# Optimization experiments

Measured on AMD Instinct MI355X. Metric: run time of the kernel, lower is better.

Reference implementation:

```python
"""One inference step of a hybrid decoder trunk with parallel head groups (Hymba-style).

Each layer: adaLN(c)-modulated RMSNorm -> ONE combined input projection whose columns
are partitioned into [pool group u (POOL_WIDTH) | retention q | k | v | gate (RET_WIDTH each)].
Mixer A: causal multi-scale pooling over four channel groups (trailing windows 2,4,8,16,
cumulative-sum form, mean minus the token itself, per-group linear map, per-channel scale).
Mixer B: multi-scale retention (per-head decay gamma_h, rotary rotation of q/k,
chunkwise-recurrent form with per-token causal decay mask, per-head group norm, swish gate).
Both outputs are concatenated and sent through ONE output projection, gated residual add.
Then adaLN-modulated RMSNorm -> gated MLP whose gate branch passes a causal depthwise
conv (width 3) before SiLU -> gated residual add. Final RMSNorm.

Inputs:
  x_prompt (BATCH, SEQ, D_MODEL), x_sample (DEC_BATCH, DEC_SEQ, D_MODEL)
  c_prompt (BATCH, D_MODEL), c_sample (DEC_BATCH, D_MODEL)
  state_pool (DEPTH, DEC_BATCH, POOL_BUF, POOL_WIDTH)       last 15 pooling-input rows
  state_ret  (DEPTH, DEC_BATCH, RET_HEADS, RET_HEAD_DIM, RET_HEAD_DIM)  retention matrix state
  state_conv (DEPTH, DEC_BATCH, CONV_W-1, D_FF)             last 2 up-projected gate rows
  weights (leading DEPTH axis except g_final)
Output tuple:
  (y_prompt (BATCH, SEQ, D_MODEL),
   y_sample (DEC_BATCH, DEC_SEQ, D_MODEL),
   new_pool_prompt (DEPTH, BATCH, POOL_BUF, POOL_WIDTH),
   new_ret_prompt  (DEPTH, BATCH, RET_HEADS, RET_HEAD_DIM, RET_HEAD_DIM),
   new_conv_prompt (DEPTH, BATCH, CONV_W-1, D_FF),
   new_pool_sample (DEPTH, DEC_BATCH, POOL_BUF, POOL_WIDTH),
   new_ret_sample  (DEPTH, DEC_BATCH, RET_HEADS, RET_HEAD_DIM, RET_HEAD_DIM),
   new_conv_sample (DEPTH, DEC_BATCH, CONV_W-1, D_FF))
"""
import jax, jax.numpy as jnp
from jax import lax

D_MODEL = 1024
BATCH = 8
SEQ = 2048
DEPTH = 1
DEC_BATCH = 128
DEC_SEQ = 1
PAST_LEN = 16384

MIX_WIDTH = D_MODEL
POOL_WIDTH = MIX_WIDTH // 4
POOL_WINDOWS = (2, 4, 8, 16)
POOL_GROUPS = len(POOL_WINDOWS)
POOL_GROUP_DIM = POOL_WIDTH // POOL_GROUPS
POOL_BUF = max(POOL_WINDOWS) - 1
RET_WIDTH = MIX_WIDTH - POOL_WIDTH
RET_HEAD_DIM = 128
RET_HEADS = RET_WIDTH // RET_HEAD_DIM
RET_CHUNK = 128
ROPE_BASE = 10000.0
D_FF = ((8 * D_MODEL // 3 + 127) // 128) * 128
CONV_W = 3
N_MOD = 6
IN_COLS = POOL_WIDTH + 4 * RET_WIDTH
EPS = 1e-6
F32 = jnp.float32


def rmsnorm(x, g):
    xf = x.astype(F32)
    y = xf * lax.rsqrt(jnp.mean(xf * xf, axis=-1, keepdims=True) + EPS)
    return (y * g.astype(F32)).astype(x.dtype)


def rope(x, pos):
    half = x.shape[-1] // 2
    inv = ROPE_BASE ** (-jnp.arange(half, dtype=F32) / half)
    ang = pos.astype(F32)[:, None] * inv[None, :]
    cos, sin = jnp.cos(ang), jnp.sin(ang)
    x1, x2 = x[..., :half], x[..., half:]
    return jnp.concatenate([x1 * cos - x2 * sin, x1 * sin + x2 * cos], axis=-1)


def ret_log_gammas():
    return jnp.log(1.0 - jnp.exp2(-5.0 - jnp.arange(RET_HEADS, dtype=F32)))


def pool_mix(u_ext, pos0, w_pool, ls_pool):
    B = u_ext.shape[0]
    L = u_ext.shape[1] - POOL_BUF
    uf = u_ext.astype(F32)
    cs = jnp.concatenate([jnp.zeros_like(uf[:, :1]), jnp.cumsum(uf, axis=1)], axis=1)
    hi = POOL_BUF + 1 + jnp.arange(L)
    pos = pos0 + jnp.arange(L)
    u_new = uf[:, POOL_BUF:]
    outs = []
    for g, w in enumerate(POOL_WINDOWS):
        lo_c, hi_c = g * POOL_GROUP_DIM, (g + 1) * POOL_GROUP_DIM
        csg = cs[:, :, lo_c:hi_c]
        s = csg[:, hi] - csg[:, hi - w]
        cnt = jnp.minimum(w, pos + 1).astype(F32)
        outs.append(s / cnt[None, :, None] - u_new[:, :, lo_c:hi_c])
    p = jnp.stack(outs, axis=2)
    y = jnp.einsum('blgc,gcd->blgd', p, w_pool.astype(F32)).reshape(B, L, POOL_WIDTH)
    return y * ls_pool.astype(F32)


def retention(q, k, v, s0):
    B, H, L, d = q.shape
    C = RET_CHUNK if L % RET_CHUNK == 0 else L
    NC = L // C
    lg = ret_log_gammas()
    j = jnp.arange(C, dtype=F32)
    diff = j[:, None] - j[None, :]
    mask = jnp.where(diff >= 0, jnp.exp(lg[:, None, None] * jnp.maximum(diff, 0.0)), 0.0)
    q_dec = jnp.exp(lg[:, None] * (j + 1.0))[None, :, :, None]
    k_dec = jnp.exp(lg[:, None] * (C - 1.0 - j))[None, :, :, None]
    chunk_dec = jnp.exp(lg * C)[None, :, None, None]

    def step(s, qkv):
        qc, kc, vc = qkv
        att = jnp.einsum('bhid,bhjd->bhij', qc, kc) * mask
        o = (jnp.einsum('bhij,bhjd->bhid', att, vc)
             + jnp.einsum('bhik,bhkv->bhiv', qc, s) * q_dec)
        s_new = s * chunk_dec + jnp.einsum('bhjk,bhjv->bhkv', kc * k_dec, vc)
        return s_new, o

    split = lambda t: jnp.moveaxis(t.reshape(B, H, NC, C, d), 2, 0)
    s_fin, o = lax.scan(step, s0, (split(q), split(k), split(v)))
    o = jnp.moveaxis(o, 0, 2).reshape(B, H, L, d)
    return o, s_fin


def block(x, c, pool_prev, ret_prev, conv_prev, pos0,
          g_mix, g_ffn, w_ada, b_ada, w_in, w_pool, ls_pool, w_out,
          w_ffn_in, conv_w, conv_b, w_ffn_out):
    B, L, _ = x.shape
    mod = (jax.nn.silu(c.astype(F32)) @ w_ada + b_ada).reshape(B, N_MOD, 1, D_MODEL)
    sh_m, sc_m, gt_m, sh_f, sc_f, gt_f = (mod[:, i] for i in range(N_MOD))

    h = rmsnorm(x, g_mix) * (1.0 + sc_m) + sh_m
    z = h @ w_in
    P, R = POOL_WIDTH, RET_WIDTH
    u, q, k, v, gate = jnp.split(z, [P, P + R, P + 2 * R, P + 3 * R], axis=-1)

    u_ext = jnp.concatenate([pool_prev.astype(u.dtype), u], axis=1)
    pool_out = pool_mix(u_ext, pos0, w_pool, ls_pool)

    heads = lambda t: t.reshape(B, L, RET_HEADS, RET_HEAD_DIM).transpose(0, 2, 1, 3).astype(F32)
    pos = pos0 + jnp.arange(L)
    qh = rope(heads(q), pos)
    kh = rope(heads(k), pos) * (RET_HEAD_DIM ** -0.5)
    o, s_new = retention(qh, kh, heads(v), ret_prev.astype(F32))
    mu = jnp.mean(o, axis=-1, keepdims=True)
    var = jnp.mean(jnp.square(o - mu), axis=-1, keepdims=True)
    o = ((o - mu) * lax.rsqrt(var + EPS)).transpose(0, 2, 1, 3).reshape(B, L, RET_WIDTH)
    ret_out = jax.nn.silu(gate.astype(F32)) * o

    mix = jnp.concatenate([pool_out, ret_out], axis=-1) @ w_out
    x = x + gt_m * mix

    h = rmsnorm(x, g_ffn) * (1.0 + sc_f) + sh_f
    a, b = jnp.split(h @ w_ffn_in, [D_FF], axis=-1)
    a_ext = jnp.concatenate([conv_prev.astype(a.dtype), a], axis=1)
    acc = a_ext[:, 0:L] * conv_w[0]
    for i in range(1, CONV_W):
        acc = acc + a_ext[:, i:i + L] * conv_w[i]
    f = (jax.nn.silu(acc + conv_b) * b) @ w_ffn_out
    x = x + gt_f * f
    return x, u_ext[:, -POOL_BUF:], s_new, a_ext[:, -(CONV_W - 1):]


def setup_inputs(seed: int = 0) -> dict:
    key = jax.random.key(seed)
    ks = jax.random.split(key, 24)
    n = lambda k, s, scale: jax.random.normal(k, s, F32) * scale
    return {
        "x_prompt": n(ks[0], (BATCH, SEQ, D_MODEL), 1.0),
        "x_sample": n(ks[1], (DEC_BATCH, DEC_SEQ, D_MODEL), 1.0),
        "c_prompt": n(ks[2], (BATCH, D_MODEL), 1.0),
        "c_sample": n(ks[3], (DEC_BATCH, D_MODEL), 1.0),
        "state_pool": n(ks[4], (DEPTH, DEC_BATCH, POOL_BUF, POOL_WIDTH), 1.0),
        "state_ret": n(ks[5], (DEPTH, DEC_BATCH, RET_HEADS, RET_HEAD_DIM, RET_HEAD_DIM), 0.5),
        "state_conv": n(ks[6], (DEPTH, DEC_BATCH, CONV_W - 1, D_FF), 1.0),
        "g_mix": 1.0 + n(ks[7], (DEPTH, D_MODEL), 0.05),
        "g_ffn": 1.0 + n(ks[8], (DEPTH, D_MODEL), 0.05),
        "w_ada": n(ks[9], (DEPTH, D_MODEL, N_MOD * D_MODEL), 0.5 * D_MODEL ** -0.5),
        "b_ada": n(ks[10], (DEPTH, N_MOD * D_MODEL), 0.01),
        "w_in": n(ks[11], (DEPTH, D_MODEL, IN_COLS), D_MODEL ** -0.5),
        "w_pool": n(ks[12], (DEPTH, POOL_GROUPS, POOL_GROUP_DIM, POOL_GROUP_DIM), POOL_GROUP_DIM ** -0.5),
        "ls_pool": 1.0 + n(ks[13], (DEPTH, POOL_WIDTH), 0.1),
        "w_out": n(ks[14], (DEPTH, MIX_WIDTH, D_MODEL), MIX_WIDTH ** -0.5),
        "w_ffn_in": n(ks[15], (DEPTH, D_MODEL, 2 * D_FF), D_MODEL ** -0.5),
        "conv_w": n(ks[16], (DEPTH, CONV_W, D_FF), CONV_W ** -0.5),
        "conv_b": n(ks[17], (DEPTH, D_FF), 0.01),
        "w_ffn_out": n(ks[18], (DEPTH, D_FF, D_MODEL), D_FF ** -0.5),
        "g_final": 1.0 + n(ks[19], (D_MODEL,), 0.05),
    }


def reference(x_prompt, x_sample, c_prompt, c_sample, state_pool, state_ret, state_conv,
              g_mix, g_ffn, w_ada, b_ada, w_in, w_pool, ls_pool, w_out,
              w_ffn_in, conv_w, conv_b, w_ffn_out, g_final):
    yp, ys = x_prompt, x_sample
    bp = x_prompt.shape[0]
    pp_pool, pp_ret, pp_conv, sp_pool, sp_ret, sp_conv = [], [], [], [], [], []
    for l in range(DEPTH):
        params = (g_mix[l], g_ffn[l], w_ada[l], b_ada[l], w_in[l], w_pool[l], ls_pool[l],
                  w_out[l], w_ffn_in[l], conv_w[l], conv_b[l], w_ffn_out[l])
        yp, a1, a2, a3 = block(yp, c_prompt,
                               jnp.zeros((bp, POOL_BUF, POOL_WIDTH), x_prompt.dtype),
                               jnp.zeros((bp, RET_HEADS, RET_HEAD_DIM, RET_HEAD_DIM), F32),
                               jnp.zeros((bp, CONV_W - 1, D_FF), x_prompt.dtype),
                               0, *params)
        ys, b1, b2, b3 = block(ys, c_sample, state_pool[l], state_ret[l], state_conv[l],
                               PAST_LEN, *params)
        pp_pool.append(a1); pp_ret.append(a2); pp_conv.append(a3)
        sp_pool.append(b1); sp_ret.append(b2); sp_conv.append(b3)
    yp = rmsnorm(yp, g_final)
    ys = rmsnorm(ys, g_final)
    return (yp, ys, jnp.stack(pp_pool), jnp.stack(pp_ret), jnp.stack(pp_conv),
            jnp.stack(sp_pool), jnp.stack(sp_ret), jnp.stack(sp_conv))
```

## Files before the change

kernel.hip:

```cpp
#include <hip/hip_runtime.h>
#include <hip/hip_cooperative_groups.h>
#include <cstdio>
#include <cstdint>
namespace cg = cooperative_groups;

#ifndef MK_MULTI_LAUNCH
#define MK_MULTI_LAUNCH 0
#endif
#ifndef MK_XCD_BARRIER
#define MK_XCD_BARRIER 1
#endif

namespace pg8 {
#define PG8_LAS __attribute__((address_space(3)))
typedef unsigned short bf16_t;
typedef short bf16x8 __attribute__((ext_vector_type(8)));
typedef float f32x4 __attribute__((ext_vector_type(4)));
typedef unsigned u32x4 __attribute__((ext_vector_type(4)));
constexpr int BM = 256, BK = 64, HALF = 128, HTB = HALF * BK * 2  , STAGE_BYTES = 8 * HTB, NXCD = 8, WGM = 8;

__host__ __device__ __forceinline__ int lds_byte(int r, int c) { const int st = (r >> 4) * 2 + (c >> 5), rr = r & 15, cc = c & 31, ob = rr * 64 + cc * 2; return st * 1024 + (ob ^ (((ob >> 9) & 1) << 5)); }
__host__ __device__ __forceinline__ void stage_rc(int b, int& R, int& C) { const int st = b / 1024, sb = b % 1024, swz = sb ^ (((sb >> 9) & 1) << 5); R = (st >> 1) * 16 + swz / 64; C = (st & 1) * 32 + (swz % 64) / 2; }
__host__ __device__ __forceinline__ int perm32(int rho) { const int n = rho >> 4, i = rho & 15; return 8 * (i >> 2) + 4 * n + (i & 3); }

// ... 317 lines not shown
                    if (region == 0) {
                        const int c0 = 128 * h + p0;
                        *(u32x2*)(U + (size_t)r * PW + c0) = (u32x2){pk2(v0[0], v0[1]), pk2(v0[2], v0[3])};
                        *(u32x2*)(U + (size_t)r * PW + c0 + 64) = (u32x2){pk2(v1[0], v1[1]), pk2(v1[2], v1[3])};
                        if (samp) { float* o = out + O_PS + ((size_t)bs * 15 + 14) * PW + c0; *(f32x4*)o = v0; *(f32x4*)(o + 64) = v1; }
                        else if (t >= SEQ - 15) { float* o = out + O_PP + ((size_t)b * 15 + (t - (SEQ - 15))) * PW + c0; *(f32x4*)o = v0; *(f32x4*)(o + 64) = v1; }
                    } else if (region == 1 || region == 2) {
                        const float* cs = rope + (size_t)(samp ? SEQ : t) * 128 + p0;
                        const f32x4 c4 = *(const f32x4*)cs, s4 = *(const f32x4*)(cs + 64);
                        f32x4 o1 = v0 * c4 - v1 * s4, o2 = v0 * s4 + v1 * c4;
                        if (region == 2) { o1 = o1 * 0.08838834764831845f; o2 = o2 * 0.08838834764831845f; }
                        bf16_t* dst = (region == 1 ? Q : Kb) + (size_t)r * RW + h * HD + p0;
                        *(u32x2*)dst = (u32x2){pk2(o1[0], o1[1]), pk2(o1[2], o1[3])};
                        *(u32x2*)(dst + 64) = (u32x2){pk2(o2[0], o2[1]), pk2(o2[2], o2[3])};
                        if (region == 2 && !samp) {
                            const float kd = exp2f((float)(127 - (t & 127)) * lg);
                            bf16_t* kt = KT + ((size_t)(b * NH + h) * HD + p0) * SEQ + t;
#pragma unroll
                            for (int e = 0; e < 4; ++e) { kt[(size_t)e * SEQ] = (bf16_t)f2bf(o1[e] * kd); kt[(size_t)(64 + e) * SEQ] = (bf16_t)f2bf(o2[e] * kd); }
                        }
                    } else if (region == 3) {
                        if (samp) { float* o = VS + (size_t)bs * RW + h * HD + p0; *(f32x4*)o = v0; *(f32x4*)(o + 64) = v1; }
                        else {
                            bf16_t* vt = VT + ((size_t)(b * NH + h) * HD + p0) * SEQ + t;
#pragma unroll
                            for (int e = 0; e < 4; ++e) { vt[(size_t)e * SEQ] = (bf16_t)f2bf(v0[e]); vt[(size_t)(64 + e) * SEQ] = (bf16_t)f2bf(v1[e]); }
                        }
                    } else {
                        bf16_t* dst = GATE + (size_t)r * RW + h * HD + p0;
                        *(u32x2*)dst = (u32x2){pk2(silu_f(v0[0]), silu_f(v0[1])), pk2(silu_f(v0[2]), silu_f(v0[3]))};
                        *(u32x2*)(dst + 64) = (u32x2){pk2(silu_f(v1[0]), silu_f(v1[1])), pk2(silu_f(v1[2]), silu_f(v1[3]))};
                    }
                }
        }
    }
};
struct EpiRes {
    static constexpr bool PERM = false, AFTER_DRAIN = false;
    const float *xp, *xs; const float* mod; int gate_i; float* outy; int from_out;
    __device__ __forceinline__ void operator()(const f32x4 (&acc)[2][2][4][2], const pg8::Unit& u, int wr, int wc, int fr, int fq) const {
#pragma unroll
        for (int ai = 0; ai < 2; ++ai)
#pragma unroll
            for (int m = 0; m < 4; ++m) {
                const int r = u.pm * 256 + ai * 128 + wr * 64 + m * 16 + fr;
                if (r >= MR) continue;
                const int nb = r < MP ? (r >> 11) : BP + (r - MP);
                const float* base = from_out ? outy + (size_t)r * D : (r < MP ? xp + (size_t)r * D : xs + (size_t)(r - MP) * D);
                const float* gp = mod + (size_t)nb * NMODC + gate_i * D;
#pragma unroll
                for (int bj = 0; bj < 2; ++bj)
#pragma unroll
                    for (int n = 0; n < 2; ++n) {
                        const int c = u.pn * 256 + bj * 128 + wc * 32 + n * 16 + fq * 4;
                        const f32x4 bv = *(const f32x4*)(base + c), gv = *(const f32x4*)(gp + c);
                        *(f32x4*)(outy + (size_t)r * D + c) = bv + gv * acc[ai][bj][m][n];
                    }
            }
    }
};
struct EpiFfn {
    static constexpr bool PERM = false, AFTER_DRAIN = false;
    bf16_t* Gb; float *AT, *AH, *BH; const float *cw, *cb, *sconv; float* out; LAS float* tail;
    __device__ __forceinline__ void operator()(const f32x4 (&acc)[2][2][4][2], const pg8::Unit& u, int wr, int wc, int fr, int fq) const {
        asm volatile("" : "+v"(fr), "+v"(fq));
        const int lane = fq * 16 + fr, pm = u.pm;
        int ca[2];
#pragma unroll
        for (int n = 0; n < 2; ++n) ca[n] = 128 * u.pn + 32 * wc + 16 * n + 4 * fq;
        if (pm == MP / 256) {
#pragma unroll
            for (int m = 0; m < 4; ++m)
#pragma unroll
                for (int n = 0; n < 2; ++n) {
                    const int bs = wr * 64 + m * 16 + fr;
                    const f32x4 a = acc[0][0][m][n], bb = acc[0][1][m][n];
                    const f32x4 s0 = *(const f32x4*)(sconv + ((size_t)bs * 2 + 0) * DFF + ca[n]), s1 = *(const f32x4*)(sconv + ((size_t)bs * 2 + 1) * DFF + ca[n]);
                    const f32x4 w0 = *(const f32x4*)(cw + ca[n]), w1 = *(const f32x4*)(cw + DFF + ca[n]), w2 = *(const f32x4*)(cw + 2 * DFF + ca[n]), cbv = *(const f32x4*)(cb + ca[n]);
                    const f32x4 cv = w0 * s0 + w1 * s1 + w2 * a + cbv;
                    f32x4 g;
#pragma unroll
                    for (int e = 0; e < 4; ++e) g[e] = silu_f(cv[e]) * bb[e];
                    *(u32x2*)(Gb + (size_t)(MP + bs) * DFF + ca[n]) = (u32x2){pk2(g[0], g[1]), pk2(g[2], g[3])};
                    *(f32x4*)(out + O_CS + ((size_t)bs * 2 + 0) * DFF + ca[n]) = s1;
                    *(f32x4*)(out + O_CS + ((size_t)bs * 2 + 1) * DFF + ca[n]) = a;
                }
            return;
        }
        if (fr >= 14) {
#pragma unroll
            for (int ai = 0; ai < 2; ++ai)
#pragma unroll
                for (int n = 0; n < 2; ++n) {
                    const f32x4 v = acc[ai][0][3][n];
                    *(LAS f32x4*)(tail + (((ai * 2 + wr) * 4 + wc) * 2 + (fr - 14)) * 32 + 16 * n + 4 * fq) = v;
                    if (ai == 1 && wr == 1) {
                        *(f32x4*)(AT + ((size_t)pm * 2 + (fr - 14)) * DFF + ca[n]) = v;
                        if ((pm & 7) == 7) *(f32x4*)(out + O_CP + ((size_t)(pm >> 3) * 2 + (fr - 14)) * DFF + ca[n]) = v;
                    }
                }
        }
        LDS_SYNC();
#pragma unroll
        for (int n = 0; n < 2; ++n) {
            const int can = 128 * u.pn + 32 * wc + 16 * n + 4 * fq;
            const f32x4 w0 = *(const f32x4*)(cw + can), w1 = *(const f32x4*)(cw + DFF + can), w2 = *(const f32x4*)(cw + 2 * DFF + can), cbv = *(const f32x4*)(cb + can);
#pragma unroll
            for (int ai = 0; ai < 2; ++ai) {
                const int s = ai * 2 + wr;
                f32x4 prev = (f32x4){0.f, 0.f, 0.f, 0.f};
                if (s > 0 && fr >= 14) prev = *(const LAS f32x4*)(tail + ((((s - 1) * 4) + wc) * 2 + (fr - 14)) * 32 + 16 * n + 4 * fq);
#pragma unroll
                for (int m = 0; m < 4; ++m) {
                    const int r = pm * 256 + ai * 128 + wr * 64 + m * 16 + fr;
                    const bool top = (s == 0 && m == 0 && fr < 2 && (pm & 7) != 0);
                    const f32x4 cur = acc[ai][0][m][n], bb = acc[ai][1][m][n];
                    f32x4 g;
#pragma unroll
                    for (int e = 0; e < 4; ++e) {
                        const float c1 = __shfl(cur[e], lane - 1), c2 = __shfl(cur[e], lane - 2), q1 = __shfl(prev[e], lane + 15), q2 = __shfl(prev[e], lane + 14);
                        const float a1 = fr >= 1 ? c1 : q1, a2 = fr >= 2 ? c2 : q2;
                        g[e] = silu_f(w0[e] * a2 + w1[e] * a1 + w2[e] * cur[e] + cbv[e]) * bb[e];
                    }
                    if (top) { *(f32x4*)(AH + ((size_t)pm * 2 + fr) * DFF + can) = cur; *(f32x4*)(BH + ((size_t)pm * 2 + fr) * DFF + can) = bb; }
                    else *(u32x2*)(Gb + (size_t)r * DFF + can) = (u32x2){pk2(g[0], g[1]), pk2(g[2], g[3])};
                    prev = cur;
                    asm volatile("" ::: "memory");
                }
            }
        }
    }
};

__device__ __forceinline__ void pool_matvec(LAS float* pbuf, int ntok, int row0, const float* w_pool, const float* ls_pool, bf16_t* MIX) {
    const int tid = threadIdx.x, d = tid & 63, g = (tid >> 6) & 3, half = tid >> 8;
    float wc[64];
#pragma unroll
    for (int c = 0; c < 64; ++c) wc[c] = w_pool[(size_t)(g * 64 + c) * 64 + d];
    const float ls = ls_pool[g * 64 + d];
    const int per = ntok >> 1;
    for (int tt = half * per; tt < (half + 1) * per; ++tt) {
        const LAS f32x4* pp = (const LAS f32x4*)(pbuf + tt * 256 + g * 64);
        float y = 0.f;
#pragma unroll
        for (int c4 = 0; c4 < 16; ++c4) { const f32x4 p4 = pp[c4]; y += p4[0] * wc[4 * c4] + p4[1] * wc[4 * c4 + 1] + p4[2] * wc[4 * c4 + 2] + p4[3] * wc[4 * c4 + 3]; }
        MIX[(size_t)(row0 + tt) * D + g * 64 + d] = (bf16_t)f2bf(y * ls);
    }
}

__device__ __forceinline__ void phase3(LAS unsigned char* lds, int G, const bf16_t* U, const bf16_t* Q, const bf16_t* Kb, const bf16_t* KT, const bf16_t* VT, const bf16_t* GATE,
                                       const float* VS, const float* state_pool, const float* state_ret, const float* w_pool, const float* ls_pool,
                                       bf16_t* SPREV, bf16_t* MIX, float* out) {
    const int tid = threadIdx.x, lane = tid & 63, w = __builtin_amdgcn_readfirstlane(tid >> 6), fr = lane & 15, fq = lane >> 4;
    constexpr int N_SCAN = NBH * 4, N_SRET = BS * NH, N_POOLP = MP / 32, N_POOLS = BS / 8;
    constexpr int NIT = N_SCAN + N_SRET + N_POOLP + N_POOLS;
    for (int it = blockIdx.x; it < NIT; it += G) {
        if (it < N_SCAN) {
            const int bh = it >> 2, dv0 = 32 * (it & 3), h = bh % NH;
            const float gC = exp2f(128.f * lg2_gamma(h));
            const bf16_t* vt = VT + ((size_t)bh * HD + dv0 + fr) * SEQ + fq * 8;
            const bf16_t* kt = KT + ((size_t)bh * HD + 16 * w + fr) * SEQ + fq * 8;
            f32x4 acc[2]; acc[0] = (f32x4){0.f, 0.f, 0.f, 0.f}; acc[1] = acc[0];
            bf16x8 A[2][4], B[4];
#pragma unroll
            for (int ks = 0; ks < 4; ++ks) { B[ks] = *(const bf16x8*)(kt + ks * 32); A[0][ks] = *(const bf16x8*)(vt + ks * 32); A[1][ks] = *(const bf16x8*)(vt + (size_t)16 * SEQ + ks * 32); }
#pragma unroll 1
            for (int c = 0; c < NCH; ++c) {
                bf16_t* sp = SPREV + (((size_t)bh * NCH + c) * HD + dv0 + 4 * fq) * HD + 16 * w + fr;
#pragma unroll
                for (int mt = 0; mt < 2; ++mt)
#pragma unroll
                    for (int j = 0; j < 4; ++j) sp[(size_t)(16 * mt + j) * HD] = (bf16_t)f2bf(acc[mt][j]);
                bf16x8 A2[2][4], B2[4];
                const int cn = c + 1 < NCH ? c + 1 : c;
#pragma unroll
                for (int ks = 0; ks < 4; ++ks) { B2[ks] = *(const bf16x8*)(kt + cn * 128 + ks * 32); A2[0][ks] = *(const bf16x8*)(vt + cn * 128 + ks * 32); A2[1][ks] = *(const bf16x8*)(vt + (size_t)16 * SEQ + cn * 128 + ks * 32); }
                acc[0] = acc[0] * gC; acc[1] = acc[1] * gC;
#pragma unroll
                for (int ks = 0; ks < 4; ++ks) { acc[0] = mfma16(A[0][ks], B[ks], acc[0]); acc[1] = mfma16(A[1][ks], B[ks], acc[1]); }
#pragma unroll
                for (int ks = 0; ks < 4; ++ks) { B[ks] = B2[ks]; A[0][ks] = A2[0][ks]; A[1][ks] = A2[1][ks]; }
            }
            float* o = out + O_RP + ((size_t)bh * HD + 16 * w + fr) * HD + dv0 + 4 * fq;
            *(f32x4*)o = acc[0]; *(f32x4*)(o + 16) = acc[1];
        } else if (it < N_SCAN + N_SRET) {
            const int id = it - N_SCAN, bs = id / NH, h = id % NH, row = MP + bs;
            const float gam = 1.0f - exp2f(-5.0f - (float)h);
            LAS float* red = (LAS float*)lds;
            LAS float* qv = red + 16 * 128;
            if (tid < 256) { const int i = tid & 127; qv[tid] = bf2f((tid < 128 ? Q : Kb)[(size_t)row * RW + h * HD + i]); }
            LDS_SYNC();
            const int dkg = tid >> 5, c4 = tid & 31;
            const f32x4 v4 = *(const f32x4*)(VS + (size_t)bs * RW + h * HD + 4 * c4);
            const float* s0 = state_ret + (((size_t)bs * NH + h) * HD + dkg * 8) * HD + 4 * c4;
            float* sn = out + O_RS + (((size_t)bs * NH + h) * HD + dkg * 8) * HD + 4 * c4;
            f32x4 part = (f32x4){0.f, 0.f, 0.f, 0.f};
#pragma unroll
            for (int i = 0; i < 8; ++i) {
                const f32x4 s = *(const f32x4*)(s0 + (size_t)i * HD);
                const float qd = qv[dkg * 8 + i], kd = qv[128 + dkg * 8 + i];
                part = part + s * qd;
                *(f32x4*)(sn + (size_t)i * HD) = s * gam + v4 * kd;
            }
            *(LAS f32x4*)(red + dkg * 128 + 4 * c4) = part;
            LDS_SYNC();
            if (w == 0) {
                float qk = 0.f;
#pragma unroll
                for (int i = 0; i < 2; ++i) qk += qv[lane + 64 * i] * qv[128 + lane + 64 * i];
                qk = wave_sum(qk);
                float o[2], s1 = 0.f;
#pragma unroll
                for (int i = 0; i < 2; ++i) { const int dv = lane + 64 * i; float a = 0.f;
#pragma unroll
                    for (int g = 0; g < 16; ++g) a += red[g * 128 + dv];
                    o[i] = qk * VS[(size_t)bs * RW + h * HD + dv] + gam * a; s1 += o[i]; }
                const float mu = wave_sum(s1) * (1.f / HD);
                float s2 = 0.f;
#pragma unroll
                for (int i = 0; i < 2; ++i) { o[i] -= mu; s2 += o[i] * o[i]; }
                const float rstd = rsqrtf(wave_sum(s2) * (1.f / HD) + EPS);
#pragma unroll
                for (int i = 0; i < 2; ++i) { const int dv = lane + 64 * i;
                    MIX[(size_t)row * D + PW + h * HD + dv] = (bf16_t)f2bf(o[i] * rstd * bf2f(GATE[(size_t)row * RW + h * HD + dv])); }
            }
            LDS_SYNC();
        } else if (it < N_SCAN + N_SRET + N_POOLP) {
            const int tile = it - N_SCAN - N_SRET, r0 = tile * 32, t0 = r0 & (SEQ - 1);
            LAS float* ub = (LAS float*)lds;
            LAS float* pb = ub + 47 * 256;
            for (int idx = tid; idx < 47 * 256; idx += 512) { const int rr = idx >> 8, ch = idx & 255, t = t0 - 15 + rr;
                ub[idx] = t >= 0 ? bf2f(U[(size_t)(r0 - 15 + rr) * PW + ch]) : 0.f; }
            LDS_SYNC();
            { const int ch = tid & 255, g = ch >> 6, wn = 2 << g;
#pragma unroll 1
              for (int i = 0; i < 16; ++i) { const int tt = (tid >> 8) * 16 + i; float s = 0.f;
                  for (int k = 0; k < wn; ++k) s += ub[(15 + tt - k) * 256 + ch];
                  const int cnt = min(wn, t0 + tt + 1);
                  pb[tt * 256 + ch] = s / (float)cnt - ub[(15 + tt) * 256 + ch]; } }
            LDS_SYNC();
            pool_matvec(pb, 32, r0, w_pool, ls_pool, MIX);
            LDS_SYNC();
        } else {
            const int s0i = (it - N_SCAN - N_SRET - N_POOLP) * 8;
            LAS float* pb = (LAS float*)lds;
            { const int ch = tid & 255, g = ch >> 6, wn = 2 << g;
#pragma unroll 1
              for (int i = 0; i < 4; ++i) { const int sidx = (tid >> 8) * 4 + i, bs = s0i + sidx;
                  const float un = bf2f(U[(size_t)(MP + bs) * PW + ch]); float s = un;
                  for (int j = 0; j < 15; ++j) { const float hv = state_pool[((size_t)bs * 15 + j) * PW + ch];
                      if (j >= 16 - wn) s += hv;
                      if (j >= 1) out[O_PS + ((size_t)bs * 15 + j - 1) * PW + ch] = hv; }
                  pb[sidx * 256 + ch] = s / (float)wn - un; } }
            LDS_SYNC();
            pool_matvec(pb, 8, MP + s0i, w_pool, ls_pool, MIX);
            LDS_SYNC();
        }
    }
}

constexpr int RT_STRIDE = 272, RT_TILE = 128 * RT_STRIDE;
__device__ __forceinline__ bf16x8 rt_frag(const LAS unsigned char* tile, int row, int kel) { return *(const LAS bf16x8*)(tile + row * RT_STRIDE + kel * 2); }
__device__ __forceinline__ void phase4(LAS unsigned char* lds, int G, const bf16_t* Q, const bf16_t* Kb, const bf16_t* VT, const bf16_t* SPREV, const bf16_t* GATE, bf16_t* MIX) {
    const int tid = threadIdx.x, lane = tid & 63, w = __builtin_amdgcn_readfirstlane(tid >> 6), wr = w >> 2, wc = w & 3, fr = lane & 15, fq = lane >> 4;
    LAS unsigned char* Tq = lds; LAS unsigned char* Tk = lds + RT_TILE; LAS unsigned char* Tv = lds + 2 * RT_TILE; LAS unsigned char* Ts = lds + 3 * RT_TILE;
    LAS float* red1 = (LAS float*)(lds + 4 * RT_TILE); LAS float* red2 = red1 + 512;
    for (int it = blockIdx.x; it < NBH * NCH; it += G) {
        const int bh = it / NCH, c = it % NCH, b = bh / NH, h = bh % NH;
        int lf = lane; asm volatile("" : "+v"(lf));
        const int fr = lf & 15, fq = lf >> 4;
        const float lg = lg2_gamma(h);
        const size_t row0 = (size_t)b * SEQ + c * 128;
#pragma unroll
        for (int i = 0; i < 4; ++i) {
            const int idx = tid + 512 * i, row = idx >> 4, ch = idx & 15;
            const u32x4 vq = *(const u32x4*)(Q + (row0 + row) * RW + h * HD + ch * 8);
            const u32x4 vk = *(const u32x4*)(Kb + (row0 + row) * RW + h * HD + ch * 8);
            const u32x4 vv = *(const u32x4*)(VT + ((size_t)bh * HD + row) * SEQ + c * 128 + ch * 8);
            const u32x4 vs = *(const u32x4*)(SPREV + (((size_t)bh * NCH + c) * HD + row) * HD + ch * 8);
            *(LAS u32x4*)(Tq + row * RT_STRIDE + ch * 16) = vq; *(LAS u32x4*)(Tk + row * RT_STRIDE + ch * 16) = vk;
            *(LAS u32x4*)(Tv + row * RT_STRIDE + ch * 16) = vv; *(LAS u32x4*)(Ts + row * RT_STRIDE + ch * 16) = vs;
        }
        BLOCK_SYNC();
        f32x4 sa[4][2], o[4][2];
#pragma unroll
        for (int mt = 0; mt < 4; ++mt)
#pragma unroll
            for (int nt = 0; nt < 2; ++nt) { sa[mt][nt] = (f32x4){0.f, 0.f, 0.f, 0.f}; o[mt][nt] = sa[mt][nt]; }
#pragma unroll 1
        for (int ks = 0; ks < 4; ++ks) {
            bf16x8 a[4], bk[2], bs[2];
#pragma unroll
            for (int mt = 0; mt < 4; ++mt) a[mt] = rt_frag(Tq, 64 * wr + 16 * mt + fr, ks * 32 + fq * 8);
#pragma unroll
            for (int nt = 0; nt < 2; ++nt) { bk[nt] = rt_frag(Tk, 32 * wc + 16 * nt + fr, ks * 32 + fq * 8); bs[nt] = rt_frag(Ts, 32 * wc + 16 * nt + fr, ks * 32 + fq * 8); }
#pragma unroll
            for (int mt = 0; mt < 4; ++mt)
#pragma unroll
                for (int nt = 0; nt < 2; ++nt) { sa[mt][nt] = mfma16(a[mt], bk[nt], sa[mt][nt]); o[mt][nt] = mfma16(a[mt], bs[nt], o[mt][nt]); }
        }
        LDS_SYNC();
#pragma unroll
        for (int mt = 0; mt < 4; ++mt)
#pragma unroll
            for (int j = 0; j < 4; ++j) {
                const int i = 64 * wr + 16 * mt + 4 * fq + j;
                const float qd = exp2f((float)(i + 1) * lg);
#pragma unroll
                for (int nt = 0; nt < 2; ++nt) {
                    const int jj = 32 * wc + 16 * nt + fr, dl = i - jj;
                    const float mv = dl >= 0 ? sa[mt][nt][j] * exp2f((float)dl * lg) : 0.f;
                    *(LAS bf16_t*)(Tk + i * RT_STRIDE + jj * 2) = (bf16_t)f2bf(mv);
                    o[mt][nt][j] *= qd;
                }
                asm volatile("" ::: "memory");
            }
        LDS_SYNC();
#pragma unroll 1
        for (int ks = 0; ks < 4; ++ks) {
            if (32 * ks > 64 * wr + 63) continue;
            bf16x8 a[4], bv[2];
#pragma unroll
            for (int mt = 0; mt < 4; ++mt) a[mt] = rt_frag(Tk, 64 * wr + 16 * mt + fr, ks * 32 + fq * 8);
#pragma unroll
            for (int nt = 0; nt < 2; ++nt) bv[nt] = rt_frag(Tv, 32 * wc + 16 * nt + fr, ks * 32 + fq * 8);
#pragma unroll
            for (int mt = 0; mt < 4; ++mt)
#pragma unroll
                for (int nt = 0; nt < 2; ++nt) o[mt][nt] = mfma16(a[mt], bv[nt], o[mt][nt]);
        }
#pragma unroll
        for (int mt = 0; mt < 4; ++mt)
#pragma unroll
            for (int j = 0; j < 4; ++j) {
                float s = o[mt][0][j] + o[mt][1][j];
                s += __shfl_xor(s, 1); s += __shfl_xor(s, 2); s += __shfl_xor(s, 4); s += __shfl_xor(s, 8);
                if (fr == 0) red1[(64 * wr + 16 * mt + 4 * fq + j) * 4 + wc] = s;
            }
        LDS_SYNC();
#pragma unroll
        for (int mt = 0; mt < 4; ++mt)
#pragma unroll
            for (int j = 0; j < 4; ++j) {
                const int i = 64 * wr + 16 * mt + 4 * fq + j;
                const f32x4 rs = *(const LAS f32x4*)(red1 + i * 4);
                const float mu = ((rs[0] + rs[1]) + (rs[2] + rs[3])) * (1.f / HD);
                o[mt][0][j] -= mu; o[mt][1][j] -= mu;
                float s = o[mt][0][j] * o[mt][0][j] + o[mt][1][j] * o[mt][1][j];
                s += __shfl_xor(s, 1); s += __shfl_xor(s, 2); s += __shfl_xor(s, 4); s += __shfl_xor(s, 8);
                if (fr == 0) red2[i * 4 + wc] = s;
            }
        LDS_SYNC();
#pragma unroll
        for (int mt = 0; mt < 4; ++mt)
#pragma unroll
            for (int j = 0; j < 4; ++j) {
                const int i = 64 * wr + 16 * mt + 4 * fq + j;
                const f32x4 rs = *(const LAS f32x4*)(red2 + i * 4);
                const float rstd = rsqrtf(((rs[0] + rs[1]) + (rs[2] + rs[3])) * (1.f / HD) + EPS);
#pragma unroll
                for (int nt = 0; nt < 2; ++nt) {
                    const int dv = 32 * wc + 16 * nt + fr;
                    const float gt = bf2f(GATE[(row0 + i) * RW + h * HD + dv]);
                    MIX[(row0 + i) * D + PW + h * HD + dv] = (bf16_t)f2bf(o[mt][nt][j] * rstd * gt);
                }
                asm volatile("" ::: "memory");
            }
        BLOCK_SYNC();
    }
}

__device__ __forceinline__ void phase_fix(int G, const float* AT, const float* AH, const float* BH, const float* cw, const float* cb, bf16_t* Gb) {
    const int total = 64 * 2 * DFF;
    for (int idx = blockIdx.x * 512 + threadIdx.x; idx < total; idx += G * 512) {
        const int pm = idx / (2 * DFF), rem = idx % (2 * DFF), rr = rem / DFF, c = rem % DFF;
        if ((pm & 7) == 0) continue;
        const float a_m1 = rr == 0 ? AT[((size_t)(pm - 1) * 2 + 1) * DFF + c] : AH[((size_t)pm * 2 + 0) * DFF + c];
        const float a_m2 = rr == 0 ? AT[((size_t)(pm - 1) * 2 + 0) * DFF + c] : AT[((size_t)(pm - 1) * 2 + 1) * DFF + c];
        const float a0 = AH[((size_t)pm * 2 + rr) * DFF + c], bb = BH[((size_t)pm * 2 + rr) * DFF + c];
        const float cv = cw[c] * a_m2 + cw[DFF + c] * a_m1 + cw[2 * DFF + c] * a0 + cb[c];
        Gb[((size_t)pm * 256 + rr) * DFF + c] = (bf16_t)f2bf(silu_f(cv) * bb);
    }
}

#define XB_TMO      128
#define XB_XCNT(j)  (256  + 64 * (j))
#define XB_XSUB(j)  (1280 + 64 * (j))
#define XB_XGEN(j)  (2304 + 64 * (j))
#define XB_TOP      3328
#define XB_TOPGEN   3392
#define XCD_BAR_WORDS 3456
#define XB_SPIN_CAP (1u << 18)

__device__ __forceinline__ unsigned xb_ld(unsigned* p)              { return __hip_atomic_load(p, __ATOMIC_RELAXED, __HIP_MEMORY_SCOPE_AGENT); }
__device__ __forceinline__ unsigned xb_add(unsigned* p, unsigned v) { return __hip_atomic_fetch_add(p, v, __ATOMIC_RELAXED, __HIP_MEMORY_SCOPE_AGENT); }
__device__ __forceinline__ unsigned xb_xcc_id() { return (unsigned)__builtin_amdgcn_s_getreg((3 << 11) | 20) & 0xFu; }
#define XB_SPIN(cond, bar) do { unsigned _sp = 0; while (cond) { __builtin_amdgcn_s_sleep(1); \
    if ((++_sp & 255u) == 0u) { if (xb_ld(&(bar)[XB_TMO])) break; if (_sp > XB_SPIN_CAP) { atomicAdd(&(bar)[XB_TMO], 1u); break; } } } } while (0)

struct XcdBarrier {
    unsigned* bar; unsigned x;
    volatile LAS unsigned* st;
};

__device__ __forceinline__ XcdBarrier xcd_barrier_post(unsigned* bar, volatile LAS unsigned* st) {
    XcdBarrier b; b.bar = bar; b.x = xb_xcc_id(); b.st = st;
    if (threadIdx.x == 0) (void)xb_add(&bar[XB_XCNT(b.x)], 1u);
    return b;
}
__device__ __forceinline__ void xcd_barrier_complete(unsigned* bar, unsigned x, unsigned& nloc, unsigned& nx) {
    const unsigned G = gridDim.x * gridDim.y * gridDim.z;
    unsigned sum, cnt, mine, sp = 0u;
    for (;;) {
        sum = 0u; cnt = 0u; mine = 0u;
#pragma unroll
        for (unsigned j = 0; j < 16; ++j) { const unsigned c = xb_ld(&bar[XB_XCNT(j)]); sum += c; cnt += (c > 0u) ? 1u : 0u; mine = (j == x) ? c : mine; }
        if (sum == G) break;
        __builtin_amdgcn_s_sleep(1);
        if ((++sp & 255u) == 0u) { if (xb_ld(&bar[XB_TMO])) break; if (sp > XB_SPIN_CAP) { atomicAdd(&bar[XB_TMO], 1u); break; } }
    }
    nloc = mine > 0u ? mine : 1u; nx = cnt > 0u ? cnt : 1u;
}

__device__ __forceinline__ void xcd_barrier(const XcdBarrier& b) {
    asm volatile("s_waitcnt vmcnt(0)" ::: "memory");
    __syncthreads();
    if (threadIdx.x == 0) {
        unsigned* bar = b.bar;
        __builtin_amdgcn_s_waitcnt(0);
        unsigned nloc = b.st[0], nx = b.st[1];
        if (nloc == 0u) { xcd_barrier_complete(bar, b.x, nloc, nx); b.st[0] = nloc; b.st[1] = nx; }
        const unsigned old = xb_add(&bar[XB_XSUB(b.x)], 1u);
        const unsigned gen = old / nloc;
        if (old + 1u == (gen + 1u) * nloc) {
            __builtin_amdgcn_fence(__ATOMIC_RELEASE, "agent");
            asm volatile("s_waitcnt vmcnt(0)" ::: "memory");
            const unsigned og = xb_add(&bar[XB_TOP], 1u);
            const unsigned tg = og / nx;
            if (og + 1u == (tg + 1u) * nx) xb_add(&bar[XB_TOPGEN], 1u);
            else XB_SPIN(xb_ld(&bar[XB_TOPGEN]) == tg, bar);
            __builtin_amdgcn_fence(__ATOMIC_ACQUIRE, "agent");
            xb_add(&bar[XB_XGEN(b.x)], 1u);
            asm volatile("s_waitcnt vmcnt(0)" ::: "memory");
        } else {
            XB_SPIN(xb_ld(&bar[XB_XGEN(b.x)]) == gen, bar);
            __builtin_amdgcn_fence(__ATOMIC_ACQUIRE, "agent");
            asm volatile("s_waitcnt vmcnt(0)" ::: "memory");
        }
    }
    __syncthreads();
}


struct Args { const float* in[20]; float* out; unsigned char* ws; int ph_lo, ph_hi; };
__global__ void __launch_bounds__(512, 2) hymba_fwd(Args args) {
    extern __shared__ __attribute__((aligned(16))) unsigned char lds_raw[];
    LAS unsigned char* lds = (LAS unsigned char*)lds_raw;
    cg::grid_group grid = cg::this_grid();
    const int G = gridDim.x;
    unsigned char* ws = args.ws; float* out = args.out;
    const float *x_p = args.in[0], *x_s = args.in[1], *c_p = args.in[2], *c_s = args.in[3], *st_pool = args.in[4], *st_ret = args.in[5], *st_conv = args.in[6],
                *g_mix = args.in[7], *g_ffn = args.in[8], *w_ada = args.in[9], *b_ada = args.in[10], *w_in = args.in[11], *w_pool = args.in[12], *ls_pool = args.in[13],
                *w_out = args.in[14], *w_fi = args.in[15], *conv_w = args.in[16], *conv_b = args.in[17], *w_fo = args.in[18], *g_fin = args.in[19];
    float* mod = (float*)(ws + WS_MOD); float* rope = (float*)(ws + WS_ROPE); float* VS = (float*)(ws + WS_VS);
    bf16_t *WTin = (bf16_t*)(ws + WS_WIN), *WTout = (bf16_t*)(ws + WS_WOUT), *WTfi = (bf16_t*)(ws + WS_WFI), *WTfo = (bf16_t*)(ws + WS_WFO);
    float *AT = (float*)(ws + WS_HALO), *AH = AT + HALO_N, *BH = AH + HALO_N;
    bf16_t *RA = (bf16_t*)(ws + WS_RA), *RB = (bf16_t*)(ws + WS_RB), *Ub = (bf16_t*)(ws + WS_U), *GATE = (bf16_t*)(ws + WS_GATE), *Qb = (bf16_t*)(ws + WS_Q), *Kb = (bf16_t*)(ws + WS_K),
           *KT = (bf16_t*)(ws + WS_KT), *VT = (bf16_t*)(ws + WS_VT), *Gb = (bf16_t*)(ws + WS_G);
    bf16_t* SPREV = (bf16_t*)(out + O_YP);
    const int lo = args.ph_lo, hi = args.ph_hi;
#if MK_XCD_BARRIER && !MK_MULTI_LAUNCH
    volatile LAS unsigned* bst = (volatile LAS unsigned*)(lds + LDS_BYTES - 64);
    if (threadIdx.x < 4) bst[threadIdx.x] = 0u;
    __syncthreads();
    XcdBarrier xbar = xcd_barrier_post((unsigned*)(ws + WS_CTL), bst);
#endif
#ifndef PH_MASK
#define PH_MASK 0x7ff
#endif
#define IN(k) (((PH_MASK >> (k)) & 1) && lo <= (k) && (k) < hi)
#if MK_XCD_BARRIER && !MK_MULTI_LAUNCH
#define SEAM(k) do { if (IN(k) && IN((k) + 1)) { if ((k) == 0) grid.sync(); else xcd_barrier(xbar); } } while (0)
#else
#define SEAM(k) do { if (IN(k) && IN((k) + 1)) { grid.sync(); } } while (0)
#endif

    if (IN(0)) phase0(lds, G, c_p, c_s, w_ada, b_ada, w_in, w_out, w_fi, w_fo, mod, rope, WTin, WTout, WTfi, WTfo);
    SEAM(0);
    if (IN(1)) norm_phase<0>(G, x_p, x_s, g_mix, mod, 0, 1, RA, nullptr);
    SEAM(1);
    if (IN(2)) {
        pg8::Gemm g{RA, WTin, MPAD, INC, D}; pg8::StaticOrder S; S.init(MPAD, INC, G, (int)blockIdx.x);
        EpiIn E{Ub, Qb, Kb, KT, VT, GATE, VS, rope, out};
        pg8::gemm_phase<EpiIn, pg8::StaticOrder, true, true>(lds, g, S, E);
    }
    SEAM(2);
    if (IN(3)) phase3(lds, G, Ub, Qb, Kb, KT, VT, GATE, VS, st_pool, st_ret, w_pool, ls_pool, SPREV, RB, out);
    SEAM(3);
    if (IN(4)) phase4(lds, G, Qb, Kb, VT, SPREV, GATE, RB);
    SEAM(4);
    if (IN(5)) {
        pg8::Gemm g{RB, WTout, MPAD, D, D}; pg8::StaticOrder S; S.init(MPAD, D, G, (int)blockIdx.x);
        EpiRes E{x_p, x_s, mod, 2, out + O_YP, 0};
        pg8::gemm_phase<EpiRes, pg8::StaticOrder, true, true>(lds, g, S, E);
    }
    SEAM(5);
    if (IN(6)) norm_phase<1>(G, nullptr, nullptr, g_ffn, mod, 3, 4, RA, out + O_YP);
    SEAM(6);
    if (IN(7)) {
        pg8::Gemm g{RA, WTfi, MPAD, NFF, D}; pg8::StaticOrder S; S.init(MPAD, NFF, G, (int)blockIdx.x);
        EpiFfn E{Gb, AT, AH, BH, conv_w, conv_b, st_conv, out, (LAS float*)(lds + LDS_X)};
        pg8::gemm_phase<EpiFfn, pg8::StaticOrder, true, true>(lds, g, S, E);
    }
    SEAM(7);
    if (IN(8)) phase_fix(G, AT, AH, BH, conv_w, conv_b, Gb);
    SEAM(8);
    if (IN(9)) {
        pg8::Gemm g{Gb, WTfo, MPAD, D, DFF}; pg8::StaticOrder S; S.init(MPAD, D, G, (int)blockIdx.x);
        EpiRes E{nullptr, nullptr, mod, 5, out + O_YP, 1};
        pg8::gemm_phase<EpiRes, pg8::StaticOrder, true, true>(lds, g, S, E);
    }
    SEAM(9);
    if (IN(10)) norm_phase<2>(G, nullptr, nullptr, g_fin, nullptr, 0, 0, nullptr, out + O_YP);
#undef IN
#undef SEAM
}

extern "C" void kernel_launch(void* const* d_in, const int* in_sizes, int n_in, void* d_out, int out_size, void* d_ws, size_t ws_size, hipStream_t stream) {
    static int grid = 0;
    if (grid == 0) {
        if (n_in != 20 || (size_t)out_size != O_END || ws_size < WS_END) { fprintf(stderr, "kernel_launch: unexpected problem shape (n_in %d, out %d, ws %zu)\n", n_in, out_size, ws_size); grid = -1; return; }
        int dev = 0, cus = 0, per_cu = 0;
        (void)hipGetDevice(&dev); (void)hipDeviceGetAttribute(&cus, hipDeviceAttributeMultiprocessorCount, dev);
        if (hipFuncSetAttribute((const void*)hymba_fwd, hipFuncAttributeMaxDynamicSharedMemorySize, LDS_BYTES) != hipSuccess) { fprintf(stderr, "kernel_launch: hipFuncSetAttribute failed\n"); grid = -1; return; }
        if (hipOccupancyMaxActiveBlocksPerMultiprocessor(&per_cu, (const void*)hymba_fwd, 512, LDS_BYTES) != hipSuccess || per_cu < 1) per_cu = 1;
        (void)hipGetLastError();
        grid = cus * per_cu;
        if (grid <= 0) grid = 256;
    }
    if (grid < 0) return;
    Args a{};
    for (int i = 0; i < 20; ++i) a.in[i] = (const float*)d_in[i];
    a.out = (float*)d_out; a.ws = (unsigned char*)d_ws;
#if MK_MULTI_LAUNCH
    for (int ph = 0; ph < NPHASE; ++ph) { a.ph_lo = ph; a.ph_hi = ph + 1; hipLaunchKernelGGL(hymba_fwd, dim3(grid), dim3(512), LDS_BYTES, stream, a); }
#else
    a.ph_lo = 0; a.ph_hi = NPHASE;
#if MK_XCD_BARRIER
    (void)hipMemsetAsync((char*)d_ws + WS_CTL, 0, 16384, stream);
#endif
    void* kargs[] = {&a};
    hipError_t e = hipLaunchCooperativeKernel((const void*)hymba_fwd, dim3(grid), dim3(512), kargs, LDS_BYTES, stream);
    if (e != hipSuccess) fprintf(stderr, "kernel_launch: cooperative launch failed: %s (grid %d)\n", hipGetErrorString(e), grid);
#endif
}
```

Measured before the change: 1.004 ms.

## Parallelize retention state scan and split sample-row projections out of GEMM phases

The retention inter-chunk state scan now runs as twice as many work items. Each item computes per-chunk K^T V products with MFMA in parallel across waves, stages them in LDS, then does a cheap serial decay-accumulate over chunks, instead of one long serial MFMA chain per item. The 128 decode-sample rows of the two output-side projections are removed from the padded GEMM phases (M shrinks from MPAD to MP). They are instead computed by small split-K MFMA items that fill idle slots in the retention phase and the conv-fix phase. A PROBE_REP macro for repeating a phase is also added, and the first seam's grid.sync condition changes, which alters barrier semantics and could affect ordering.

Result: faster. 944.7 us (-5.9%).

```diff
diff --git a/kernel.hip b/kernel.hip
--- a/kernel.hip
+++ b/kernel.hip
@@ -493,37 +493,55 @@
                                        const float* VS, const float* state_pool, const float* state_ret, const float* w_pool, const float* ls_pool,
                                        bf16_t* SPREV, bf16_t* MIX, float* out) {
     const int tid = threadIdx.x, lane = tid & 63, w = __builtin_amdgcn_readfirstlane(tid >> 6), fr = lane & 15, fq = lane >> 4;
-    constexpr int N_SCAN = NBH * 4, N_SRET = BS * NH, N_POOLP = MP / 32, N_POOLS = BS / 8;
+    constexpr int N_SCAN = NBH * 8, N_SRET = BS * NH, N_POOLP = MP / 32, N_POOLS = BS / 8;
     constexpr int NIT = N_SCAN + N_SRET + N_POOLP + N_POOLS;
     for (int it = blockIdx.x; it < NIT; it += G) {
         if (it < N_SCAN) {
-            const int bh = it >> 2, dv0 = 32 * (it & 3), h = bh % NH;
+            const int bh = it >> 3, dv0 = 32 * ((it >> 1) & 3), dk0 = 64 * (it & 1), h = bh % NH;
+            int lf = lane; asm volatile("" : "+v"(lf));
+            const int fr = lf & 15, fq = lf >> 4;
             const float gC = exp2f(128.f * lg2_gamma(h));
-            const bf16_t* vt = VT + ((size_t)bh * HD + dv0 + fr) * SEQ + fq * 8;
-            const bf16_t* kt = KT + ((size_t)bh * HD + 16 * w + fr) * SEQ + fq * 8;
-            f32x4 acc[2]; acc[0] = (f32x4){0.f, 0.f, 0.f, 0.f}; acc[1] = acc[0];
-            bf16x8 A[2][4], B[4];
-#pragma unroll
-            for (int ks = 0; ks < 4; ++ks) { B[ks] = *(const bf16x8*)(kt + ks * 32); A[0][ks] = *(const bf16x8*)(vt + ks * 32); A[1][ks] = *(const bf16x8*)(vt + (size_t)16 * SEQ + ks * 32); }
-#pragma unroll 1
-            for (int c = 0; c < NCH; ++c) {
-                bf16_t* sp = SPREV + (((size_t)bh * NCH + c) * HD + dv0 + 4 * fq) * HD + 16 * w + fr;
+            LAS float* kv = (LAS float*)lds;
+            const bf16_t* vt = VT + ((size_t)bh * HD + dv0 + fr) * SEQ + (2 * w) * 128 + fq * 8;
+            const bf16_t* kt = KT + ((size_t)bh * HD + dk0 + fr) * SEQ + (2 * w) * 128 + fq * 8;
+            bf16x8 Af[2][2][4];
+#pragma unroll
+            for (int ci = 0; ci < 2; ++ci)
 #pragma unroll
                 for (int mt = 0; mt < 2; ++mt)
 #pragma unroll
-                    for (int j = 0; j < 4; ++j) sp[(size_t)(16 * mt + j) * HD] = (bf16_t)f2bf(acc[mt][j]);
-                bf16x8 A2[2][4], B2[4];
-                const int cn = c + 1 < NCH ? c + 1 : c;
-#pragma unroll
-                for (int ks = 0; ks < 4; ++ks) { B2[ks] = *(const bf16x8*)(kt + cn * 128 + ks * 32); A2[0][ks] = *(const bf16x8*)(vt + cn * 128 + ks * 32); A2[1][ks] = *(const bf16x8*)(vt + (size_t)16 * SEQ + cn * 128 + ks * 32); }
-                acc[0] = acc[0] * gC; acc[1] = acc[1] * gC;
-#pragma unroll
-                for (int ks = 0; ks < 4; ++ks) { acc[0] = mfma16(A[0][ks], B[ks], acc[0]); acc[1] = mfma16(A[1][ks], B[ks], acc[1]); }
-#pragma unroll
-                for (int ks = 0; ks < 4; ++ks) { B[ks] = B2[ks]; A[0][ks] = A2[0][ks]; A[1][ks] = A2[1][ks]; }
-            }
-            float* o = out + O_RP + ((size_t)bh * HD + 16 * w + fr) * HD + dv0 + 4 * fq;
-            *(f32x4*)o = acc[0]; *(f32x4*)(o + 16) = acc[1];
+                    for (int ks = 0; ks < 4; ++ks) Af[ci][mt][ks] = *(const bf16x8*)(vt + (size_t)(16 * mt) * SEQ + ci * 128 + ks * 32);
+#pragma unroll
+            for (int ci = 0; ci < 2; ++ci)
+#pragma unroll
+                for (int nt = 0; nt < 4; ++nt) {
+                    bf16x8 Bf[4];
+#pragma unroll
+                    for (int ks = 0; ks < 4; ++ks) Bf[ks] = *(const bf16x8*)(kt + (size_t)(16 * nt) * SEQ + ci * 128 + ks * 32);
+#pragma unroll
+                    for (int mt = 0; mt < 2; ++mt) {
+                        f32x4 a = (f32x4){0.f, 0.f, 0.f, 0.f};
+#pragma unroll
+                        for (int ks = 0; ks < 4; ++ks) a = mfma16(Bf[ks], Af[ci][mt][ks], a);
+                        *(LAS f32x4*)(kv + ((2 * w + ci) * 32 + 16 * mt + fr) * 64 + 16 * nt + 4 * fq) = a;
+                    }
+                }
+            LDS_SYNC();
+            {
+                const int dv = tid >> 4, dk4 = (tid & 15) * 4;
+                f32x4 sv = (f32x4){0.f, 0.f, 0.f, 0.f};
+                bf16_t* sp = SPREV + (((size_t)bh * NCH) * HD + dv0 + dv) * HD + dk0 + dk4;
+#pragma unroll 4
+                for (int c = 0; c < NCH; ++c) {
+                    *(u32x2*)(sp + (size_t)c * HD * HD) = (u32x2){pk2(sv[0], sv[1]), pk2(sv[2], sv[3])};
+                    const f32x4 k4 = *(const LAS f32x4*)(kv + (c * 32 + dv) * 64 + dk4);
+                    sv = sv * gC + k4;
+                }
+                float* o = out + O_RP + ((size_t)bh * HD + dk0 + dk4) * HD + dv0 + dv;
+#pragma unroll
+                for (int e = 0; e < 4; ++e) o[(size_t)e * HD] = sv[e];
+            }
+            LDS_SYNC();
         } else if (it < N_SCAN + N_SRET) {
             const int id = it - N_SCAN, bs = id / NH, h = id % NH, row = MP + bs;
             const float gam = 1.0f - exp2f(-5.0f - (float)h);
@@ -600,13 +618,43 @@
     }
 }
 
+__device__ __forceinline__ void sample_proj_item(LAS unsigned char* lds, int item, const bf16_t* A, const bf16_t* Bt, int K, const float* base, const float* mod, int gate_i, float* outy) {
+    const int tid = threadIdx.x, w = __builtin_amdgcn_readfirstlane(tid >> 6), kh = w >> 2, rq = w & 3;
+    int lf = tid & 63; asm volatile("" : "+v"(lf));
+    const int fr = lf & 15, fq = lf >> 4;
+    const int n0 = item * 16, Kh = K >> 1;
+    const bf16_t* ap = A + (size_t)(MP + 32 * rq + fr) * K + kh * Kh + fq * 8;
+    const bf16_t* bp = Bt + (size_t)(n0 + fr) * K + kh * Kh + fq * 8;
+    f32x4 acc[2]; acc[0] = (f32x4){0.f, 0.f, 0.f, 0.f}; acc[1] = acc[0];
+#pragma unroll 4
+    for (int k = 0; k < Kh; k += 32) {
+        const bf16x8 b = *(const bf16x8*)(bp + k), a0 = *(const bf16x8*)(ap + k), a1 = *(const bf16x8*)(ap + (size_t)16 * K + k);
+        acc[0] = mfma16(b, a0, acc[0]); acc[1] = mfma16(b, a1, acc[1]);
+    }
+    LAS f32x4* xr = (LAS f32x4*)lds;
+    if (kh == 1) { xr[(rq * 2 + 0) * 64 + lf] = acc[0]; xr[(rq * 2 + 1) * 64 + lf] = acc[1]; }
+    LDS_SYNC();
+    if (kh == 0) {
+#pragma unroll
+        for (int mt = 0; mt < 2; ++mt) {
+            const f32x4 v = acc[mt] + xr[(rq * 2 + mt) * 64 + lf];
+            const int m = 32 * rq + 16 * mt + fr, c = n0 + 4 * fq;
+            const f32x4 bv = *(const f32x4*)(base + (size_t)m * D + c), gv = *(const f32x4*)(mod + (size_t)(BP + m) * NMODC + gate_i * D + c);
+            *(f32x4*)(outy + (size_t)(MP + m) * D + c) = bv + gv * v;
+        }
+    }
+    LDS_SYNC();
+}
+
 constexpr int RT_STRIDE = 272, RT_TILE = 128 * RT_STRIDE;
 __device__ __forceinline__ bf16x8 rt_frag(const LAS unsigned char* tile, int row, int kel) { return *(const LAS bf16x8*)(tile + row * RT_STRIDE + kel * 2); }
-__device__ __forceinline__ void phase4(LAS unsigned char* lds, int G, const bf16_t* Q, const bf16_t* Kb, const bf16_t* VT, const bf16_t* SPREV, const bf16_t* GATE, bf16_t* MIX) {
+__device__ __forceinline__ void phase4(LAS unsigned char* lds, int G, const bf16_t* Q, const bf16_t* Kb, const bf16_t* VT, const bf16_t* SPREV, const bf16_t* GATE, bf16_t* MIX,
+                                       const bf16_t* WTout, const float* x_s, const float* mod, float* outy) {
     const int tid = threadIdx.x, lane = tid & 63, w = __builtin_amdgcn_readfirstlane(tid >> 6), wr = w >> 2, wc = w & 3, fr = lane & 15, fq = lane >> 4;
     LAS unsigned char* Tq = lds; LAS unsigned char* Tk = lds + RT_TILE; LAS unsigned char* Tv = lds + 2 * RT_TILE; LAS unsigned char* Ts = lds + 3 * RT_TILE;
     LAS float* red1 = (LAS float*)(lds + 4 * RT_TILE); LAS float* red2 = red1 + 512;
-    for (int it = blockIdx.x; it < NBH * NCH; it += G) {
+    for (int it = blockIdx.x; it < NBH * NCH + D / 16; it += G) {
+        if (it >= NBH * NCH) { sample_proj_item(lds, it - NBH * NCH, MIX, WTout, D, x_s, mod, 2, outy); continue; }
         const int bh = it / NCH, c = it % NCH, b = bh / NH, h = bh % NH;
         int lf = lane; asm volatile("" : "+v"(lf));
         const int fr = lf & 15, fq = lf >> 4;
@@ -711,7 +759,9 @@
     }
 }
 
-__device__ __forceinline__ void phase_fix(int G, const float* AT, const float* AH, const float* BH, const float* cw, const float* cb, bf16_t* Gb) {
+__device__ __forceinline__ void phase_fix(LAS unsigned char* lds, int G, const float* AT, const float* AH, const float* BH, const float* cw, const float* cb, bf16_t* Gb,
+                                          const bf16_t* WTfo, const float* mod, float* outy) {
+    for (int it = G - 1 - (int)blockIdx.x; it < D / 16; it += G) sample_proj_item(lds, it, Gb, WTfo, DFF, outy + (size_t)MP * D, mod, 5, outy);
     const int total = 64 * 2 * DFF;
     for (int idx = blockIdx.x * 512 + threadIdx.x; idx < total; idx += G * 512) {
         const int pm = idx / (2 * DFF), rem = idx % (2 * DFF), rr = rem / DFF, c = rem % DFF;
@@ -821,50 +871,58 @@
 #endif
 #define IN(k) (((PH_MASK >> (k)) & 1) && lo <= (k) && (k) < hi)
 #if MK_XCD_BARRIER && !MK_MULTI_LAUNCH
-#define SEAM(k) do { if (IN(k) && IN((k) + 1)) { if ((k) == 0) grid.sync(); else xcd_barrier(xbar); } } while (0)
+#define SEAM(k) do { if (IN(k) && IN((k) + 1)) { if (lo < 0) grid.sync(); else xcd_barrier(xbar); } } while (0)
+#define SEAMX() xcd_barrier(xbar)
 #else
 #define SEAM(k) do { if (IN(k) && IN((k) + 1)) { grid.sync(); } } while (0)
+#define SEAMX() grid.sync()
 #endif
 
-    if (IN(0)) phase0(lds, G, c_p, c_s, w_ada, b_ada, w_in, w_out, w_fi, w_fo, mod, rope, WTin, WTout, WTfi, WTfo);
+#ifndef PROBE_REP
+#define PROBE_REP (-1)
+#endif
+#define PHASE(k, ...) do { if (IN(k)) { __VA_ARGS__; if (PROBE_REP == (k)) { SEAMX(); __VA_ARGS__; } } } while (0)
+    PHASE(0, phase0(lds, G, c_p, c_s, w_ada, b_ada, w_in, w_out, w_fi, w_fo, mod, rope, WTin, WTout, WTfi, WTfo));
     SEAM(0);
-    if (IN(1)) norm_phase<0>(G, x_p, x_s, g_mix, mod, 0, 1, RA, nullptr);
+    PHASE(1, norm_phase<0>(G, x_p, x_s, g_mix, mod, 0, 1, RA, nullptr));
     SEAM(1);
-    if (IN(2)) {
+    PHASE(2, {
         pg8::Gemm g{RA, WTin, MPAD, INC, D}; pg8::StaticOrder S; S.init(MPAD, INC, G, (int)blockIdx.x);
         EpiIn E{Ub, Qb, Kb, KT, VT, GATE, VS, rope, out};
         pg8::gemm_phase<EpiIn, pg8::StaticOrder, true, true>(lds, g, S, E);
-    }
+    });
     SEAM(2);
-    if (IN(3)) phase3(lds, G, Ub, Qb, Kb, KT, VT, GATE, VS, st_pool, st_ret, w_pool, ls_pool, SPREV, RB, out);
+    PHASE(3, phase3(lds, G, Ub, Qb, Kb, KT, VT, GATE, VS, st_pool, st_ret, w_pool, ls_pool, SPREV, RB, out));
     SEAM(3);
-    if (IN(4)) phase4(lds, G, Qb, Kb, VT, SPREV, GATE, RB);
+    PHASE(4, phase4(lds, G, Qb, Kb, VT, SPREV, GATE, RB, WTout, x_s, mod, out + O_YP));
     SEAM(4);
-    if (IN(5)) {
-        pg8::Gemm g{RB, WTout, MPAD, D, D}; pg8::StaticOrder S; S.init(MPAD, D, G, (int)blockIdx.x);
+    PHASE(5, {
+        pg8::Gemm g{RB, WTout, MP, D, D}; pg8::StaticOrder S; S.init(MP, D, G, (int)blockIdx.x);
         EpiRes E{x_p, x_s, mod, 2, out + O_YP, 0};
         pg8::gemm_phase<EpiRes, pg8::StaticOrder, true, true>(lds, g, S, E);
-    }
+    });
     SEAM(5);
-    if (IN(6)) norm_phase<1>(G, nullptr, nullptr, g_ffn, mod, 3, 4, RA, out + O_YP);
+    PHASE(6, norm_phase<1>(G, nullptr, nullptr, g_ffn, mod, 3, 4, RA, out + O_YP));
     SEAM(6);
-    if (IN(7)) {
+    PHASE(7, {
         pg8::Gemm g{RA, WTfi, MPAD, NFF, D}; pg8::StaticOrder S; S.init(MPAD, NFF, G, (int)blockIdx.x);
         EpiFfn E{Gb, AT, AH, BH, conv_w, conv_b, st_conv, out, (LAS float*)(lds + LDS_X)};
         pg8::gemm_phase<EpiFfn, pg8::StaticOrder, true, true>(lds, g, S, E);
-    }
+    });
     SEAM(7);
-    if (IN(8)) phase_fix(G, AT, AH, BH, conv_w, conv_b, Gb);
+    PHASE(8, phase_fix(lds, G, AT, AH, BH, conv_w, conv_b, Gb, WTfo, mod, out + O_YP));
     SEAM(8);
-    if (IN(9)) {
-        pg8::Gemm g{Gb, WTfo, MPAD, D, DFF}; pg8::StaticOrder S; S.init(MPAD, D, G, (int)blockIdx.x);
+    PHASE(9, {
+        pg8::Gemm g{Gb, WTfo, MP, D, DFF}; pg8::StaticOrder S; S.init(MP, D, G, (int)blockIdx.x);
         EpiRes E{nullptr, nullptr, mod, 5, out + O_YP, 1};
         pg8::gemm_phase<EpiRes, pg8::StaticOrder, true, true>(lds, g, S, E);
-    }
+    });
     SEAM(9);
-    if (IN(10)) norm_phase<2>(G, nullptr, nullptr, g_fin, nullptr, 0, 0, nullptr, out + O_YP);
+    PHASE(10, norm_phase<2>(G, nullptr, nullptr, g_fin, nullptr, 0, 0, nullptr, out + O_YP));
+#undef PHASE
 #undef IN
 #undef SEAM
+#undef SEAMX
 }
 
 extern "C" void kernel_launch(void* const* d_in, const int* in_sizes, int n_in, void* d_out, int out_size, void* d_ws, size_t ws_size, hipStream_t stream) {
```
